# Kernel tuning notes

Measured on AMD Instinct MI355X. Metric: run time of the kernel, lower is better.

The kernel has to match this reference:

```python
import jax, jax.numpy as jnp
from jax import lax

D_MODEL = 1024
BATCH = 4
SEQ = 8192
DEPTH = 1

N_META = 16
HEAD_DIM = 64
SB_HEADS = D_MODEL // (2 * HEAD_DIM)
RW_HEADS = D_MODEL // (2 * HEAD_DIM)
SB_WIDTH = SB_HEADS * HEAD_DIM
RW_WIDTH = RW_HEADS * HEAD_DIM
DECAY_LORA = 64
AAA_LORA = 64
GATE_LORA = 128
RW_SHIFT_WIDTH = 3 * RW_WIDTH + DECAY_LORA + AAA_LORA + GATE_LORA
P_IN = 3 * SB_WIDTH + RW_SHIFT_WIDTH + 2 * D_MODEL
D_FF = -(-8 * D_MODEL // (3 * 256)) * 256
Q_BLOCK = 128
RMS_EPS = 1e-6
GN_EPS = 64e-5


def rms_norm(x, g):
    xf = x.astype(jnp.float32)
    y = xf * lax.rsqrt(jnp.mean(xf * xf, axis=-1, keepdims=True) + RMS_EPS)
    return (y * g.astype(jnp.float32)).astype(x.dtype)


def token_shift(p, mu):
    prev = jnp.pad(p, ((0, 0), (1, 0), (0, 0)))[:, :-1]
    return p + mu * (prev - p)


def sb_block(q_blk, q_pos, k, v):
    T = k.shape[2]
    z = jnp.einsum('bhqd,bhsd->bhqs', q_blk, k).astype(jnp.float32) * (HEAD_DIM ** -0.5)
    visible = jnp.arange(T)[None, :] < q_pos[:, None]
    neg_log_1m_beta = jnp.where(visible, jax.nn.softplus(z), 0.0)
    between = lax.cumsum(neg_log_1m_beta, axis=3, reverse=True) - neg_log_1m_beta
    weights = jnp.where(visible, jnp.exp(jax.nn.log_sigmoid(z) - between), 0.0)
    return jnp.einsum('bhqs,bhsd->bhqd', weights.astype(v.dtype), v)


def stick_breaking_attention(q, k, v):
    B, T, _ = q.shape
    S = T - N_META
    nb = S // Q_BLOCK
    to_heads = lambda t: t.reshape(B, T, SB_HEADS, HEAD_DIM).transpose(0, 2, 1, 3)
    q, k, v = to_heads(q), to_heads(k), to_heads(v)
    lead = sb_block(q[:, :, :N_META], jnp.arange(N_META), k, v)
    qb = q[:, :, N_META:].reshape(B, SB_HEADS, nb, Q_BLOCK, HEAD_DIM).transpose(2, 0, 1, 3, 4)
    starts = N_META + Q_BLOCK * jnp.arange(nb)
    body = lambda args: sb_block(args[0], args[1] + jnp.arange(Q_BLOCK), k, v)
    out = lax.map(body, (qb, starts))
    out = out.transpose(1, 2, 0, 3, 4).reshape(B, SB_HEADS, S, HEAD_DIM)
    o = jnp.concatenate([lead, out], axis=2)
    return o.transpose(0, 2, 1, 3).reshape(B, T, SB_WIDTH)


def rwkv7_scan(r, decay, k, v, kk, a):
    B, T, H, N = r.shape

    def step(S, inp):
        r_t, w_t, k_t, v_t, kk_t, a_t = inp
        sa = jnp.einsum('bhvk,bhk->bhv', S, -kk_t)
        S = (S * w_t[:, :, None, :] + sa[..., None] * (kk_t * a_t)[:, :, None, :]
             + v_t[..., None] * k_t[:, :, None, :])
        y = jnp.einsum('bhvk,bhk->bhv', S, r_t)
        return S, y

    xs = tuple(jnp.moveaxis(t, 1, 0) for t in (r, decay, k, v, kk, a))
    S0 = jnp.zeros((B, H, N, N), jnp.float32)
    _, ys = lax.scan(step, S0, xs)
    return jnp.moveaxis(ys, 0, 1)


def rwkv7_time_mix(r, k, v, xw, xa, xg, decay_up, decay_base, aaa_up, aaa_base, gate_up,
                   k_k, k_a, r_k, ln_gain, ln_bias):
    B, T, _ = r.shape
    f32 = jnp.float32
    heads = lambda t: t.astype(f32).reshape(B, T, RW_HEADS, HEAD_DIM)
    w_log = -jax.nn.softplus(-(decay_base + jnp.tanh(xw) @ decay_up)) - 0.5
    decay = jnp.exp(-jnp.exp(w_log.astype(f32)))
    a = jax.nn.sigmoid(aaa_base + xa @ aaa_up)
    g = jax.nn.sigmoid(xg) @ gate_up
    kk = heads(k * k_k)
    kk = kk / jnp.maximum(jnp.sqrt(jnp.sum(kk * kk, axis=-1, keepdims=True)), 1e-12)
    k = k * (1.0 + (a - 1.0) * k_a)
    rh, kh, vh, ah = heads(r), heads(k), heads(v), heads(a)
    y = rwkv7_scan(rh, heads(decay), kh, vh, kk, ah)
    mu = jnp.mean(y, axis=-1, keepdims=True)
    var = jnp.mean(jnp.square(y - mu), axis=-1, keepdims=True)
    y = ((y - mu) * lax.rsqrt(var + GN_EPS)).reshape(B, T, RW_WIDTH)
    y = y * ln_gain.astype(f32) + ln_bias.astype(f32)
    bonus = jnp.sum(rh * kh * r_k.astype(f32), axis=-1, keepdims=True) * vh
    y = (y + bonus.reshape(B, T, RW_WIDTH)) * g.astype(f32)
    return y.astype(r.dtype)


def setup_inputs(seed: int = 0) -> dict:
    key = jax.random.key(seed)
    ks = jax.random.split(key, 26)
    nrm = lambda k, shape, s: jax.random.normal(k, shape, jnp.float32) * s
    L = DEPTH
    return {
        'x': nrm(ks[0], (BATCH, SEQ, D_MODEL), 1.0),
        'meta_tokens': nrm(ks[1], (N_META, D_MODEL), 1.0),
        'norm_mix_pre': 1.0 + nrm(ks[2], (L, D_MODEL), 0.05),
        'norm_mix_post': 1.0 + nrm(ks[3], (L, D_MODEL), 0.05),
        'w_in': nrm(ks[4], (L, D_MODEL, P_IN), D_MODEL ** -0.5),
        'rw_shift_mu': jax.random.uniform(ks[5], (L, RW_SHIFT_WIDTH), jnp.float32),
        'rw_decay_up': nrm(ks[6], (L, DECAY_LORA, RW_WIDTH), 0.5 * DECAY_LORA ** -0.5),
        'rw_decay_base': jax.random.uniform(ks[7], (L, RW_WIDTH), jnp.float32, -6.0, -1.0),
        'rw_aaa_up': nrm(ks[8], (L, AAA_LORA, RW_WIDTH), AAA_LORA ** -0.5),
        'rw_aaa_base': nrm(ks[9], (L, RW_WIDTH), 0.1),
        'rw_gate_up': nrm(ks[10], (L, GATE_LORA, RW_WIDTH), GATE_LORA ** -0.5),
        'rw_k_k': 0.85 + nrm(ks[11], (L, RW_WIDTH), 0.1),
        'rw_k_a': 1.0 + nrm(ks[12], (L, RW_WIDTH), 0.1),
        'rw_r_k': nrm(ks[13], (L, RW_HEADS, HEAD_DIM), 0.1),
        'rw_ln_gain': 1.0 + nrm(ks[14], (L, RW_WIDTH), 0.05),
        'rw_ln_bias': nrm(ks[15], (L, RW_WIDTH), 0.02),
        'w_branch_sb': nrm(ks[16], (L, SB_WIDTH, D_MODEL), SB_WIDTH ** -0.5),
        'w_branch_rw': nrm(ks[17], (L, RW_WIDTH, D_MODEL), RW_WIDTH ** -0.5),
        'w_out': nrm(ks[18], (L, D_MODEL, D_MODEL), D_MODEL ** -0.5),
        'norm_ffn_pre': 1.0 + nrm(ks[19], (L, D_MODEL), 0.05),
        'norm_ffn_post': 1.0 + nrm(ks[20], (L, D_MODEL), 0.05),
        'w_ffn_gate': nrm(ks[21], (L, D_MODEL, D_FF), D_MODEL ** -0.5),
        'w_ffn_up': nrm(ks[22], (L, D_MODEL, D_FF), D_MODEL ** -0.5),
        'w_ffn_down': nrm(ks[23], (L, D_FF, D_MODEL), D_FF ** -0.5),
    }


def reference(x, meta_tokens, norm_mix_pre, norm_mix_post, w_in, rw_shift_mu, rw_decay_up,
              rw_decay_base, rw_aaa_up, rw_aaa_base, rw_gate_up, rw_k_k, rw_k_a, rw_r_k,
              rw_ln_gain, rw_ln_bias, w_branch_sb, w_branch_rw, w_out, norm_ffn_pre,
              norm_ffn_post, w_ffn_gate, w_ffn_up, w_ffn_down):
    B = x.shape[0]
    meta = jnp.broadcast_to(meta_tokens[None].astype(x.dtype), (B, N_META, D_MODEL))
    h = jnp.concatenate([meta, x], axis=1)
    cut = [3 * SB_WIDTH, 3 * SB_WIDTH + RW_SHIFT_WIDTH, 3 * SB_WIDTH + RW_SHIFT_WIDTH + D_MODEL]
    rw_cut = [RW_WIDTH, 2 * RW_WIDTH, 3 * RW_WIDTH, 3 * RW_WIDTH + DECAY_LORA,
              3 * RW_WIDTH + DECAY_LORA + AAA_LORA]
    for l in range(DEPTH):
        u = rms_norm(h, norm_mix_pre[l]) @ w_in[l]
        u_sb, u_rw, gate_sb, gate_rw = jnp.split(u, cut, axis=-1)
        sq, sk, sv = jnp.split(u_sb, 3, axis=-1)
        o_sb = stick_breaking_attention(sq, sk, sv)
        u_rw = token_shift(u_rw, rw_shift_mu[l])
        rr, rk, rv, rxw, rxa, rxg = jnp.split(u_rw, rw_cut, axis=-1)
        o_rw = rwkv7_time_mix(rr, rk, rv, rxw, rxa, rxg, rw_decay_up[l], rw_decay_base[l],
                              rw_aaa_up[l], rw_aaa_base[l], rw_gate_up[l], rw_k_k[l], rw_k_a[l],
                              rw_r_k[l], rw_ln_gain[l], rw_ln_bias[l])
        merged = (jax.nn.sigmoid(gate_sb) * (o_sb @ w_branch_sb[l])
                  + jax.nn.sigmoid(gate_rw) * (o_rw @ w_branch_rw[l]))
        h = h + rms_norm(merged @ w_out[l], norm_mix_post[l])
        f = rms_norm(h, norm_ffn_pre[l])
        f = (jax.nn.silu(f @ w_ffn_gate[l]) * (f @ w_ffn_up[l])) @ w_ffn_down[l]
        h = h + rms_norm(f, norm_ffn_post[l])
    return h[:, N_META:]
```

## Files before the change

### kernel.hip

```cpp
#include <hip/hip_runtime.h>
#include <hip/hip_cooperative_groups.h>
#include <cstdio>
#include <cstdint>
#include <type_traits>
namespace cg = cooperative_groups;

#ifndef MULTI_LAUNCH
#define MULTI_LAUNCH 0
#endif

typedef unsigned short bf16_t;
typedef short bf16x8 __attribute__((ext_vector_type(8)));
typedef float f32x4 __attribute__((ext_vector_type(4)));
typedef float f32x2 __attribute__((ext_vector_type(2)));
typedef unsigned u32x2 __attribute__((ext_vector_type(2)));
typedef unsigned u32x4 __attribute__((ext_vector_type(4)));
typedef _Float16 h16x2 __attribute__((ext_vector_type(2)));
typedef _Float16 h16x4 __attribute__((ext_vector_type(4)));
typedef _Float16 h16x8 __attribute__((ext_vector_type(8)));

constexpr int D = 1024, NB = 4, SEQ = 8192, NMETA = 16, T = SEQ + NMETA, TP = 8320, MP = NB * TP, MS = NB * SEQ;
constexpr int PIN = 5376, DFF = 2816, NH = 8, RWS = 1792;
constexpr float RMS_EPS = 1e-6f, GN_EPS = 64e-5f;

// ... 171 lines not shown
#pragma unroll
            for (int m = 0; m < 4; ++m)
#pragma unroll
                for (int n = 0; n < 2; ++n) acc[a][b][m][n] = (f32x4){0.f, 0.f, 0.f, 0.f};
    bf16x8 At[4][2], B0[2][2], B1[2][2];
    const char* cA = (const char*)Ag + (size_t)cur.pm * tstep; const char* cB = (const char*)Btg + (size_t)cur.pn * tstep;
    PG8_STAGE(PG8_SB(0, 0), cB, voffB); PG8_STAGE(PG8_SA(0, 0), cA, voffA); PG8_STAGE(PG8_SB(0, 1), cB + hstep, voffB); PG8_STAGE(PG8_SA(0, 1), cA + hstep, voffA);
    if (wr == 1) PG8_BAR;
    PG8_WAIT_V(4); PG8_BAR;
    PG8_STAGE(PG8_SB(1, 0), cB + kstep, voffB); PG8_STAGE(PG8_SA(1, 0), cA + kstep, voffA); PG8_STAGE(PG8_SB(1, 1), cB + hstep + kstep, voffB);
    PG8_WAIT_V(6); PG8_BAR;
    for (;;) {
        const bool has_next = S.next(ui + 1, nxt);
        if (has_next && nxt.pn >= pn_from) nxt.pn += pn_add;
        const char* nA = has_next ? (const char*)Ag + (size_t)nxt.pm * tstep : cA; const char* nB = has_next ? (const char*)Btg + (size_t)nxt.pn * tstep : cB;
        for (int t = 0; t < nt; t += 2) {
            const bool last = (t == nt - 2);
            const char* a1 = cA + (size_t)(t + 1) * kstep;
            const char* a2 = last ? nA : cA + (size_t)(t + 2) * kstep; const char* b2 = last ? nB : cB + (size_t)(t + 2) * kstep;
            const char* a3 = a2 + kstep; const char* b3 = b2 + kstep;
            PG8_LDB(B0, 0, 0); PG8_SCHED; PG8_LDA(At, 0, 0); PG8_STAGE(PG8_SA(1, 1), a1 + hstep, voffA);
            PG8_WAIT_L(8); PG8_BAR; PG8_WAIT_L(0); PG8_MMA(0, 0, At, B0); PG8_BAR; PG8_SCHED;
            PG8_LDB(B1, 0, 1); PG8_STAGE(PG8_SB(0, 0), b2, voffB);
            PG8_BAR; PG8_WAIT_L(0); PG8_MMA(0, 1, At, B1); PG8_BAR;
            PG8_LDA(At, 0, 1); PG8_STAGE(PG8_SA(0, 0), a2, voffA);
            PG8_BAR; PG8_WAIT_L(0); PG8_MMA(1, 0, At, B0); PG8_BAR; PG8_SCHED;
            PG8_STAGE(PG8_SB(0, 1), b2 + hstep, voffB);
            PG8_WAIT_V(6); PG8_BAR; PG8_MMA(1, 1, At, B1); PG8_BAR;
            PG8_LDB(B0, 1, 0); PG8_SCHED; PG8_LDA(At, 1, 0); PG8_STAGE(PG8_SA(0, 1), a2 + hstep, voffA);
            PG8_WAIT_L(8); PG8_BAR; PG8_WAIT_L(0); PG8_MMA(0, 0, At, B0); PG8_BAR; PG8_SCHED;
            PG8_LDB(B1, 1, 1); PG8_STAGE(PG8_SB(1, 0), b3, voffB);
            PG8_BAR; PG8_WAIT_L(0); PG8_MMA(0, 1, At, B1); PG8_BAR;
            PG8_LDA(At, 1, 1); PG8_STAGE(PG8_SA(1, 0), a3, voffA);
            PG8_BAR; PG8_WAIT_L(0); PG8_MMA(1, 0, At, B0); PG8_BAR; PG8_SCHED;
            PG8_STAGE(PG8_SB(1, 1), b3 + hstep, voffB);
            PG8_WAIT_V(6); PG8_BAR; PG8_MMA(1, 1, At, B1); PG8_BAR;
        }
        {
            const int brow = cur.pm * BM, bcol = cur.pn * BM;
#pragma unroll
            for (int ai = 0; ai < 2; ++ai)
#pragma unroll
                for (int m = 0; m < 4; ++m) {
                    E.row(brow + ai * HALF + wr * 64 + m * 16 + fr, bcol + wc * 32, fq, acc[ai][0][m][0], acc[ai][0][m][1], acc[ai][1][m][0], acc[ai][1][m][1]);
                    asm volatile("" ::: "memory");
                }
        }
        if (!has_next) break;
#pragma unroll
        for (int a = 0; a < 2; ++a)
#pragma unroll
            for (int b = 0; b < 2; ++b)
#pragma unroll
                for (int m = 0; m < 4; ++m)
#pragma unroll
                    for (int n = 0; n < 2; ++n) acc[a][b][m][n] = (f32x4){0.f, 0.f, 0.f, 0.f};
        cur = nxt; cA = nA; cB = nB; ++ui;
    }
    PG8_WAIT_V(0);
    if (wr == 0) PG8_BAR;
    PG8_BAR;
#undef PG8_SA
#undef PG8_SB
#undef PG8_STAGE
#undef PG8_LDA
#undef PG8_LDB
#undef PG8_MMA
#undef PG8_WAIT_V
#undef PG8_WAIT_L
#undef PG8_BAR
#undef PG8_SCHED
}

template <bool PERM_> struct EpiInProj {
    static constexpr bool PERM = PERM_;
    bf16_t* qkv; _Float16* urw; bf16_t* gates;
    __device__ __forceinline__ void one(int row, int col, const f32x4& v) const {
        if (col < 1536) {
            const int which = col >> 9, hc = col & 511, h = hc >> 6, d = hc & 63, b = row / TP, t = row - b * TP;
            const float s = which == 0 ? 0.125f : 1.0f;
            u32x2 w; w.x = pk_bf16(v[0] * s, v[1] * s); w.y = pk_bf16(v[2] * s, v[3] * s);
            *(u32x2*)(qkv + (size_t)which * (QKV_ONE / 2) + ((size_t)(b * NH + h) * TP + t) * 64 + d) = w;
        } else if (col < 3328) {
            h16x4 o; o[0] = (_Float16)v[0]; o[1] = (_Float16)v[1]; o[2] = (_Float16)v[2]; o[3] = (_Float16)v[3];
            *(h16x4*)(urw + (size_t)row * RWS + (col - 1536)) = o;
        } else {
            const int b = row / TP, t = row - b * TP;
            if (t >= NMETA && t < T) {
                u32x2 w; w.x = pk_bf16(sigmoidf_(v[0]), sigmoidf_(v[1])); w.y = pk_bf16(sigmoidf_(v[2]), sigmoidf_(v[3]));
                *(u32x2*)(gates + (size_t)(b * SEQ + t - NMETA) * 2048 + (col - 3328)) = w;
            }
        }
    }
    __device__ __forceinline__ void half(int row, int col32, int fq, const f32x4& v0, const f32x4& v1) const {
        if constexpr (PERM_) {
            const int col = col32 + 8 * fq, b = row / TP, t = row - b * TP;
            if (col < 1536) {
                const int which = col >> 9, hc = col & 511, h = hc >> 6, d = hc & 63;
                const float s = which == 0 ? 0.125f : 1.0f;
                u32x4 w; w.x = pk_bf16(v0[0] * s, v0[1] * s); w.y = pk_bf16(v0[2] * s, v0[3] * s); w.z = pk_bf16(v1[0] * s, v1[1] * s); w.w = pk_bf16(v1[2] * s, v1[3] * s);
                *(u32x4*)(qkv + (size_t)which * (QKV_ONE / 2) + ((size_t)(b * NH + h) * TP + t) * 64 + d) = w;
            } else if (t >= NMETA && t < T) {
                u32x4 w; w.x = pk_bf16(sigmoidf_(v0[0]), sigmoidf_(v0[1])); w.y = pk_bf16(sigmoidf_(v0[2]), sigmoidf_(v0[3]));
                w.z = pk_bf16(sigmoidf_(v1[0]), sigmoidf_(v1[1])); w.w = pk_bf16(sigmoidf_(v1[2]), sigmoidf_(v1[3]));
                *(u32x4*)(gates + (size_t)(b * SEQ + t - NMETA) * 2048 + (col - 3328)) = w;
            }
        } else {
            if (col32 >= 1536 && col32 < 3072) {
                const int c = col32 - 1536, pos = (c & ~63) + fq * 16 + ((c & 63) >> 4) * 4;
                h16x8 o;
#pragma unroll
                for (int j = 0; j < 4; ++j) { o[j] = (_Float16)v0[j]; o[4 + j] = (_Float16)v1[j]; }
                *(h16x8*)(urw + (size_t)row * RWS + pos) = o;
            } else { one(row, col32 + 4 * fq, v0); one(row, col32 + 16 + 4 * fq, v1); }
        }
    }
    __device__ __forceinline__ void row(int r, int col32, int fq, const f32x4& a00, const f32x4& a01, const f32x4& a10, const f32x4& a11) const { half(r, col32, fq, a00, a01); half(r, col32 + HALF, fq, a10, a11); }
};
__device__ __forceinline__ void bf8_to_f(const u32x4& g, float (&f)[8]) {
#pragma unroll
    for (int i = 0; i < 4; ++i) { f[2 * i] = __uint_as_float(g[i] << 16); f[2 * i + 1] = __uint_as_float(g[i] & 0xffff0000u); }
}
struct EpiBranch1 {
    static constexpr bool PERM = true;
    bf16_t* t1; const bf16_t* gates;
    __device__ __forceinline__ void half(int row, int col32, int fq, const f32x4& v0, const f32x4& v1) const {
        const int col = col32 + 8 * fq;
        float g[8]; bf8_to_f(*(const u32x4*)(gates + (size_t)row * 2048 + col), g);
        u32x4 w; w.x = pk_bf16(v0[0] * g[0], v0[1] * g[1]); w.y = pk_bf16(v0[2] * g[2], v0[3] * g[3]); w.z = pk_bf16(v1[0] * g[4], v1[1] * g[5]); w.w = pk_bf16(v1[2] * g[6], v1[3] * g[7]);
        *(u32x4*)(t1 + (size_t)row * D + col) = w;
    }
    __device__ __forceinline__ void row(int r, int col32, int fq, const f32x4& a00, const f32x4& a01, const f32x4& a10, const f32x4& a11) const { half(r, col32, fq, a00, a01); half(r, col32 + HALF, fq, a10, a11); }
};
struct EpiBranch2 {
    static constexpr bool PERM = true;
    const bf16_t* t1; const bf16_t* gates; bf16_t* m;
    __device__ __forceinline__ void half(int row, int col32, int fq, const f32x4& v0, const f32x4& v1) const {
        const int col = col32 + 8 * fq;
        float g[8], a[8]; bf8_to_f(*(const u32x4*)(gates + (size_t)row * 2048 + 1024 + col), g); bf8_to_f(*(const u32x4*)(t1 + (size_t)row * D + col), a);
        u32x4 w; w.x = pk_bf16(a[0] + v0[0] * g[0], a[1] + v0[1] * g[1]); w.y = pk_bf16(a[2] + v0[2] * g[2], a[3] + v0[3] * g[3]);
        w.z = pk_bf16(a[4] + v1[0] * g[4], a[5] + v1[1] * g[5]); w.w = pk_bf16(a[6] + v1[2] * g[6], a[7] + v1[3] * g[7]);
        *(u32x4*)(m + (size_t)row * D + col) = w;
    }
    __device__ __forceinline__ void row(int r, int col32, int fq, const f32x4& a00, const f32x4& a01, const f32x4& a10, const f32x4& a11) const { half(r, col32, fq, a00, a01); half(r, col32 + HALF, fq, a10, a11); }
};
struct EpiF32 {
    static constexpr bool PERM = true;
    float* o;
    __device__ __forceinline__ void row(int r, int col32, int fq, const f32x4& a00, const f32x4& a01, const f32x4& a10, const f32x4& a11) const {
        float* q = o + (size_t)r * D + col32 + 8 * fq;
        *(f32x4*)q = a00; *(f32x4*)(q + 4) = a01; *(f32x4*)(q + HALF) = a10; *(f32x4*)(q + HALF + 4) = a11;
    }
};
struct EpiGU {
    static constexpr bool PERM = true;
    bf16_t* act;
    __device__ __forceinline__ void row(int r, int col32, int fq, const f32x4& g0, const f32x4& g1, const f32x4& u0, const f32x4& u1) const {
        float o[8];
#pragma unroll
        for (int j = 0; j < 4; ++j) { o[j] = g0[j] * sigmoidf_(g0[j]) * u0[j]; o[4 + j] = g1[j] * sigmoidf_(g1[j]) * u1[j]; }
        u32x4 w; w.x = pk_bf16(o[0], o[1]); w.y = pk_bf16(o[2], o[3]); w.z = pk_bf16(o[4], o[5]); w.w = pk_bf16(o[6], o[7]);
        const int pn = col32 >> 8, cin = (col32 & 255) + 8 * fq;
        *(u32x4*)(act + (size_t)r * DFF + pn * 128 + cin) = w;
    }
};

__device__ __forceinline__ void transpose_tile(const float* __restrict__ src, int K, int N, bf16_t* __restrict__ dst, int ldd, int koff, int mode, int tile) {
    float* scr = (float*)smem;
    const int ntn = N / 128, kb = tile / ntn, nb = tile % ntn, k0 = kb * 64, n0 = nb * 128, tid = threadIdx.x;
    f32x4 v[4];
#pragma unroll
    for (int i = 0; i < 4; ++i) { const int idx = tid + 512 * i, kk = idx >> 5, n4 = idx & 31; v[i] = *(const f32x4*)(src + (size_t)(k0 + kk) * N + n0 + n4 * 4); }
#pragma unroll
    for (int i = 0; i < 4; ++i) { const int idx = tid + 512 * i, kk = idx >> 5, n4 = idx & 31;
#pragma unroll
        for (int c = 0; c < 4; ++c) scr[kk * 129 + n4 * 4 + c] = v[i][c]; }
    __syncthreads();
#pragma unroll
    for (int i = 0; i < 2; ++i) {
        const int o = tid + 512 * i, n = o >> 3, kc = (o & 7) * 8;
        u32x4 w;
        w.x = pk_bf16(scr[(kc + 0) * 129 + n], scr[(kc + 1) * 129 + n]); w.y = pk_bf16(scr[(kc + 2) * 129 + n], scr[(kc + 3) * 129 + n]);
        w.z = pk_bf16(scr[(kc + 4) * 129 + n], scr[(kc + 5) * 129 + n]); w.w = pk_bf16(scr[(kc + 6) * 129 + n], scr[(kc + 7) * 129 + n]);
        const int f = n0 + n;
        const int drow = mode == 0 ? f : ((f >> 7) * 256 + (mode == 2 ? 128 : 0) + (f & 127));
        *(u32x4*)(dst + (size_t)drow * ldd + koff + k0 + kc) = w;
    }
    __syncthreads();
}

__device__ __forceinline__ void phase0(const Params& p) {
    unsigned char* ws = p.ws;
    if (blockIdx.x == 0 && threadIdx.x < 64) ((unsigned*)(ws + WS_CTL))[threadIdx.x] = 0u;
    constexpr int J0 = 16 * 42, J1 = 8 * 8, J3 = 16 * 8, J4 = 16 * 22, J6 = 44 * 8, J7 = 4, J9 = 8;
    constexpr int NT = J0 + 2 * J1 + J3 + 2 * J4 + J6 + 2 * J7 + J9;
    constexpr int NR = MP / 32;
    for (int it = blockIdx.x; it < NT + NR; it += gridDim.x) {
        if (it >= NR) {
            int r = it - NR;
            if (r < J0) { transpose_tile(p.in[4], D, PIN, (bf16_t*)(ws + WS_WIN), D, 0, 0, r); continue; } r -= J0;
            if (r < J1) { transpose_tile(p.in[16], 512, D, (bf16_t*)(ws + WS_WSB), 512, 0, 0, r); continue; } r -= J1;
            if (r < J1) { transpose_tile(p.in[17], 512, D, (bf16_t*)(ws + WS_WRW), 512, 0, 0, r); continue; } r -= J1;
            if (r < J3) { transpose_tile(p.in[18], D, D, (bf16_t*)(ws + WS_WOUT), D, 0, 0, r); continue; } r -= J3;
            if (r < J4) { transpose_tile(p.in[21], D, DFF, (bf16_t*)(ws + WS_WGU), D, 0, 1, r); continue; } r -= J4;
            if (r < J4) { transpose_tile(p.in[22], D, DFF, (bf16_t*)(ws + WS_WGU), D, 0, 2, r); continue; } r -= J4;
            if (r < J6) { transpose_tile(p.in[23], DFF, D, (bf16_t*)(ws + WS_WD), DFF, 0, 0, r); continue; } r -= J6;
            if (r < J7) { transpose_tile(p.in[6], 64, 512, (bf16_t*)(ws + WS_WL), 256, 0, 0, r); continue; } r -= J7;
            if (r < J7) { transpose_tile(p.in[8], 64, 512, (bf16_t*)(ws + WS_WL), 256, 64, 0, r); continue; } r -= J7;
            transpose_tile(p.in[10], 128, 512, (bf16_t*)(ws + WS_WL), 256, 128, 0, r);
        } else {
            const int lane = threadIdx.x & 63, row0 = it * 32 + (threadIdx.x >> 6) * 4;
            f32x4 v[4][4];
#pragma unroll
            for (int r = 0; r < 4; ++r) {
                const int row = row0 + r, b = row / TP, t = row - b * TP;
                const float* src = t < NMETA ? p.in[1] + (size_t)t * D : p.in[0] + ((size_t)b * SEQ + (t < T ? t - NMETA : 0)) * D;
#pragma unroll
                for (int j = 0; j < 4; ++j) v[r][j] = *(const f32x4*)(src + 4 * lane + 256 * j);
            }
            f32x4 g[4];
#pragma unroll
            for (int j = 0; j < 4; ++j) g[j] = *(const f32x4*)(p.in[2] + 4 * lane + 256 * j);
#pragma unroll
            for (int r = 0; r < 4; ++r) {
                const int row = row0 + r, b = row / TP, t = row - b * TP;
                float ss = 0.f;
#pragma unroll
                for (int j = 0; j < 4; ++j) ss += (v[r][j][0] * v[r][j][0] + v[r][j][1] * v[r][j][1]) + (v[r][j][2] * v[r][j][2] + v[r][j][3] * v[r][j][3]);
                const float rs = t < T ? rsqrtf(wave_sum(ss) * (1.0f / D) + RMS_EPS) : 0.f;
                bf16_t* orow = (bf16_t*)(ws + O_A0) + (size_t)row * D;
#pragma unroll
                for (int j = 0; j < 4; ++j) {
                    u32x2 w; w.x = pk_bf16(v[r][j][0] * rs * g[j][0], v[r][j][1] * rs * g[j][1]); w.y = pk_bf16(v[r][j][2] * rs * g[j][2], v[r][j][3] * rs * g[j][3]);
                    *(u32x2*)(orow + 4 * lane + 256 * j) = w;
                }
            }
        }
    }
}

__device__ __forceinline__ void phase1(const Params& p) {
    unsigned char* ws = p.ws;
    EpiInProj<false> epi{(bf16_t*)(ws + R_QKV), (_Float16*)(ws + R_URW), (bf16_t*)p.out};
    gemm_phase((const bf16_t*)(ws + O_A0), (const bf16_t*)(ws + WS_WIN), D, MP / BM, 7, epi, (int)gridDim.x, (int)blockIdx.x, 0, 6);
}

constexpr int SI_R = 0, SI_W = 1, SI_K = 2, SI_V = 3, SI_KK = 4, SI_B = 5;
constexpr int ALD = 264;
constexpr int P2_WLS = 64 * ALD * 2;
constexpr int P2_MU = P2_WLS;
constexpr int P2_AL = P2_MU + 1024;
__device__ __forceinline__ void phase2_main(const Params& p) {
    unsigned char* ws = p.ws;
    const int tid = threadIdx.x, wave = tid >> 6, lane = tid & 63, fr = lane & 15, fq = lane >> 4;
    const int h = blockIdx.x & 7, nslot = (gridDim.x >> 3) * 8, slot = (blockIdx.x >> 3) * 8 + wave;
    const _Float16* urw = (const _Float16*)(ws + R_URW);
    const float* mu = p.in[5];
    bf16_t* WLs = (bf16_t*)smem;
    float* mus = (float*)(smem + P2_MU);
    bf16_t* Al = (bf16_t*)(smem + P2_AL) + wave * (16 * ALD);
    __syncthreads();
    {
        const bf16_t* WL = (const bf16_t*)(ws + WS_WL) + (size_t)h * 64 * 256;
#pragma unroll
        for (int i = 0; i < 4; ++i) { const int idx = tid + 512 * i, row = idx >> 5, c16 = idx & 31; *(u32x4*)(WLs + row * ALD + c16 * 8) = *(const u32x4*)(WL + row * 256 + c16 * 8); }
        if (tid < 256) mus[tid] = mu[1536 + tid];
    }
    __syncthreads();
    if (blockIdx.x >= nslot) return;
    _Float16* SI = (_Float16*)(ws + R_SI);
    bf16_t* G = (bf16_t*)(ws + R_G);
    constexpr size_t SIE = (size_t)MP * 512;
#pragma unroll 1
    for (int g = slot; g < NB * 514; g += nslot) {
        const int ub = g / 514, ui = g - ub * 514, row0 = ub * TP + ui * 16;
        {
            const int half = lane >> 5, pc = (lane & 31) * 8;
            const float sA = pc < 64 ? 2.f : 1.f, sC = pc < 64 ? -1.f : 0.f;
            const bool lin = pc >= 64 && pc < 128;
            const f32x4 mA = *(const f32x4*)(mu + 1536 + pc), mB = *(const f32x4*)(mu + 1536 + pc + 4);
            h16x8 c[8], pv[8];
#pragma unroll
            for (int q = 0; q < 8; ++q) {
                const int rowa = row0 + 2 * q + half, ta = rowa % TP;
                const _Float16* cur = urw + (size_t)rowa * RWS + 1536 + pc;
                c[q] = *(const h16x8*)cur;
                pv[q] = *(const h16x8*)(ta > 0 ? cur - RWS : cur);
            }
#pragma unroll
            for (int q = 0; q < 8; ++q) {
                const int ta = (row0 + 2 * q + half) % TP;
                float o[8];
#pragma unroll
                for (int e = 0; e < 8; ++e) {
                    const float cf = (float)c[q][e], pf = ta > 0 ? (float)pv[q][e] : 0.f;
                    const float xs = cf + (e < 4 ? mA[e & 3] : mB[e & 3]) * (pf - cf);
                    const float sg = __builtin_amdgcn_rcpf(1.0f + __expf(-sA * xs));
                    o[e] = lin ? xs : sA * sg + sC;
                }
                u32x4 w; w.x = pk_bf16(o[0], o[1]); w.y = pk_bf16(o[2], o[3]); w.z = pk_bf16(o[4], o[5]); w.w = pk_bf16(o[6], o[7]);
                *(u32x4*)(Al + (2 * q + half) * ALD + pc) = w;
            }
        }
        asm volatile("s_waitcnt lgkmcnt(0)" ::: "memory");
        __builtin_amdgcn_wave_barrier();
        f32x4 acc[4];
// ... 214 lines not shown
    } else {
        const int rl = wave * 4 + (lane >> 4), sub = lane & 15;
        const bool odd_lane = lane & 1; const int yoff = (lane & 1) * 16 + rl;
        f32x4 S = {0.f, 0.f, 0.f, 0.f};
        __syncthreads();
        for (int c = 0; c < SC_NC; ++c) {
            const float* buf = (const float*)(smem + (c & 1) * SC_BUF);
            float* yb = (float*)(smem + SC_YOFF + (c & 1) * SC_YBUF);
            const float* bp = buf + sub * 4;
#define SC_LD(arr, s) (*(const f32x4*)(bp + (arr) * SC_ARR + (s) * 64))
            f32x4 r1 = SC_LD(0, 0), w1 = SC_LD(1, 0), k1 = SC_LD(2, 0), q1 = SC_LD(3, 0), n1 = SC_LD(4, 0);
            f32x4 r2 = SC_LD(0, 1), w2 = SC_LD(1, 1), k2 = SC_LD(2, 1), g2 = SC_LD(3, 1), n2 = SC_LD(4, 1);
            float v1 = buf[SC_VOFF + rl], v2 = buf[SC_VOFF + 16 + rl];
            f32x2 cf = *(const f32x2*)(buf + SC_COFF);
#pragma unroll
            for (int pr = 0; pr < SC_TC / 2; ++pr) {
                const int sn = 2 * pr + 2;
                const f32x4 r1n = SC_LD(0, sn), w1n = SC_LD(1, sn), k1n = SC_LD(2, sn), q1n = SC_LD(3, sn), n1n = SC_LD(4, sn);
                const f32x4 r2n = SC_LD(0, sn + 1), w2n = SC_LD(1, sn + 1), k2n = SC_LD(2, sn + 1), g2n = SC_LD(3, sn + 1), n2n = SC_LD(4, sn + 1);
                const float v1n = buf[SC_VOFF + sn * 16 + rl], v2n = buf[SC_VOFF + (sn + 1) * 16 + rl];
                const f32x2 cfn = *(const f32x2*)(buf + SC_COFF + (pr + 1) * 2);
                __builtin_amdgcn_sched_barrier(0x7);
                float d1 = dot4(S, q1), e2 = dot4(S, g2);
                const f32x4 t1 = S * w1 + v1 * k1;
                reduce16x2(d1, e2);
                const float d2 = e2 + v1 * cf[0] - d1 * cf[1];
                const f32x4 S1 = t1 + d1 * n1;
                const f32x4 S2 = (S1 * w2 + v2 * k2) + d2 * n2;
                float y1 = dot4(S1, r1), y2 = dot4(S2, r2);
                y1 += dppf<0xB1>(y1); y2 += dppf<0xB1>(y2);
                float yz = odd_lane ? y2 : y1;
                yz += dppf<0x122>(yz); yz += dppf<0x124>(yz); yz += dppf<0x128>(yz);
                yb[(2 * pr) * 16 + yoff] = yz;
                S = S2;
                r1 = r1n; w1 = w1n; k1 = k1n; q1 = q1n; n1 = n1n; r2 = r2n; w2 = w2n; k2 = k2n; g2 = g2n; n2 = n2n; v1 = v1n; v2 = v2n; cf = cfn;
            }
#undef SC_LD
            __syncthreads();
        }
    }
}

constexpr int KLD = 72;
__device__ __forceinline__ void attn_unit(const Params& p, int unit) {
    unsigned char* ws = p.ws;
    const int qt = unit % 65, bh = unit / 65, b = bh >> 3, h = bh & 7;
    const int tid = threadIdx.x, wave = tid >> 6, lane = tid & 63, fr = lane & 15, fq = lane >> 4;
    const bf16_t* Q = (const bf16_t*)(ws + R_QKV) + (size_t)bh * TP * 64;
    const bf16_t* Kg = Q + QKV_ONE / 2;
    const bf16_t* Vg = Q + QKV_ONE;
    bf16_t* slots = (bf16_t*)smem;
    constexpr int SLOT = 2 * 64 * KLD;
    volatile int* flags = (volatile int*)(smem + 2 * SLOT * 2);
    const int t0 = qt * 128, tq = t0 + wave * 16 + fr;
    bf16x8 qf[2];
    qf[0] = *(const bf16x8*)(Q + (size_t)tq * 64 + fq * 8);
    qf[1] = *(const bf16x8*)(Q + (size_t)tq * 64 + 32 + fq * 8);
    float qs = 0.f;
#pragma unroll
    for (int s = 0; s < 2; ++s)
#pragma unroll
        for (int e = 0; e < 8; ++e) { const float f = bf2f((unsigned short)qf[s][e]); qs += f * f; }
    qs += __shfl_xor(qs, 16); qs += __shfl_xor(qs, 32);
    const f32x4 km4 = *(const f32x4*)((const float*)(ws + WS_CTL) + 16 + bh * 4);
    const float kmax = sqrtf(fmaxf(fmaxf(km4[0], km4[1]), fmaxf(km4[2], km4[3])));
    const float zb = sqrtf(qs) * kmax * 1.0001f + 88.0f;
    float Arow = 0.f;
    f32x4 O[4];
#pragma unroll
    for (int nd = 0; nd < 4; ++nd) O[nd] = (f32x4){0.f, 0.f, 0.f, 0.f};
    const int key = tid >> 3, dc = (tid & 7) * 8, half = wave >> 2;
    auto tile_store = [&](int blk, const u32x4& kv, const u32x4& vv) {
        bf16_t* Ks_ = slots + (blk & 1) * SLOT; bf16_t* Vt_ = Ks_ + 64 * KLD;
        *(u32x4*)(Ks_ + key * KLD + dc) = kv;
#pragma unroll
        for (int e = 0; e < 4; ++e) { Vt_[(dc + 2 * e) * KLD + key] = (bf16_t)(vv[e] & 0xffffu); Vt_[(dc + 2 * e + 1) * KLD + key] = (bf16_t)(vv[e] >> 16); }
    };
    const int ktop = qt * 2 + 1;
    {
        const u32x4 k0 = *(const u32x4*)(Kg + (size_t)(ktop * 64 + key) * 64 + dc), v0 = *(const u32x4*)(Vg + (size_t)(ktop * 64 + key) * 64 + dc);
        __syncthreads();
        tile_store(ktop, k0, v0);
    }
    u32x4 kvv = *(const u32x4*)(Kg + (size_t)((ktop - 1) * 64 + key) * 64 + dc);
    u32x4 vvv = *(const u32x4*)(Vg + (size_t)((ktop - 1) * 64 + key) * 64 + dc);
    for (int kt = ktop; kt >= 0; --kt) {
        const int kb = kt - 1 + half;
        const bool done = __all(Arow > zb) || kb < 0;
        if (lane == 0) flags[wave] = done ? 1 : 0;
        __syncthreads();
        int alld = 1;
#pragma unroll
        for (int w = 0; w < 8; ++w) alld &= flags[w];
        if (alld) break;
        if (kt >= 1) {
            tile_store(kt - 1, kvv, vvv);
            if (kt >= 2) {
                kvv = *(const u32x4*)(Kg + (size_t)((kt - 2) * 64 + key) * 64 + dc);
                vvv = *(const u32x4*)(Vg + (size_t)((kt - 2) * 64 + key) * 64 + dc);
            }
        }
        asm volatile("s_waitcnt lgkmcnt(0)" ::: "memory");
        __builtin_amdgcn_s_barrier();
        if (kb < 0) continue;
        const bf16_t* Ks = slots + (kb & 1) * SLOT; const bf16_t* Vt = Ks + 64 * KLD;
        f32x4 z[4];
#pragma unroll
        for (int n = 0; n < 4; ++n) {
            z[n] = (f32x4){0.f, 0.f, 0.f, 0.f};
#pragma unroll
            for (int s = 0; s < 2; ++s) {
                const bf16x8 kf = *(const bf16x8*)(Ks + (n * 16 + fr) * KLD + s * 32 + fq * 8);
                z[n] = __builtin_amdgcn_mfma_f32_16x16x32_bf16(kf, qf[s], z[n], 0, 0, 0);
            }
        }
        float sp[4][4], lt[4], ex[4], sg[4];
#pragma unroll
        for (int n = 0; n < 4; ++n) {
#pragma unroll
            for (int j = 0; j < 4; ++j) { const int s = kb * 64 + n * 16 + fq * 4 + j; sp[n][j] = s < tq ? softplusf_(z[n][j]) : 0.f; }
            sp[n][2] += sp[n][3]; sp[n][1] += sp[n][2]; sp[n][0] += sp[n][1];
            lt[n] = sp[n][0];
            const float a = __shfl_xor(lt[n], 16), pr = lt[n] + a, c = __shfl_xor(pr, 32);
            ex[n] = fq == 3 ? 0.f : (fq == 2 ? a : (fq == 1 ? c : a + c));
            sg[n] = pr + c;
        }
        float nsuf[4]; nsuf[3] = 0.f; nsuf[2] = sg[3]; nsuf[1] = nsuf[2] + sg[2]; nsuf[0] = nsuf[1] + sg[1];
        float wgt[4][4];
#pragma unroll
        for (int n = 0; n < 4; ++n)
#pragma unroll
            for (int j = 0; j < 4; ++j) {
                const int s = kb * 64 + n * 16 + fq * 4 + j;
                const float C = Arow + nsuf[n] + ex[n] + sp[n][j];
                wgt[n][j] = s < tq ? __expf(z[n][j] - C) : 0.f;
            }
        Arow += nsuf[0] + sg[0];
#pragma unroll
        for (int ks = 0; ks < 2; ++ks) {
            u32x4 pw; pw.x = pk_bf16(wgt[2 * ks][0], wgt[2 * ks][1]); pw.y = pk_bf16(wgt[2 * ks][2], wgt[2 * ks][3]);
            pw.z = pk_bf16(wgt[2 * ks + 1][0], wgt[2 * ks + 1][1]); pw.w = pk_bf16(wgt[2 * ks + 1][2], wgt[2 * ks + 1][3]);
            const bf16x8 pf = __builtin_bit_cast(bf16x8, pw);
#pragma unroll
            for (int nd = 0; nd < 4; ++nd) {
                u32x4 vw;
                const u32x2 v0 = *(const u32x2*)(Vt + (nd * 16 + fr) * KLD + (2 * ks) * 16 + fq * 4);
                const u32x2 v1 = *(const u32x2*)(Vt + (nd * 16 + fr) * KLD + (2 * ks + 1) * 16 + fq * 4);
                vw.x = v0.x; vw.y = v0.y; vw.z = v1.x; vw.w = v1.y;
                O[nd] = __builtin_amdgcn_mfma_f32_16x16x32_bf16(pf, __builtin_bit_cast(bf16x8, vw), O[nd], 0, 0, 0);
            }
        }
    }
    __syncthreads();
    bf16_t* osb = (bf16_t*)(ws + O_OSB);
#pragma unroll
    for (int j = 0; j < 4; ++j) {
        const int t = t0 + wave * 16 + fq * 4 + j;
        if (t >= NMETA && t < T) {
#pragma unroll
            for (int nd = 0; nd < 4; ++nd) osb[(size_t)(b * SEQ + t - NMETA) * 512 + h * 64 + nd * 16 + fr] = (bf16_t)(pk_bf16(O[nd][j], 0.f) & 0xffffu);
        }
    }
}

constexpr int N_SCAN = 128, N_ATTN = 32 * 65;
__device__ __forceinline__ void sub_barrier(unsigned* ctr, unsigned target, bool arrive) {
    asm volatile("s_waitcnt vmcnt(0)" ::: "memory");
    __syncthreads();
    if (threadIdx.x == 0) {
        if (arrive) { __builtin_amdgcn_fence(__ATOMIC_RELEASE, "agent"); asm volatile("s_waitcnt vmcnt(0)" ::: "memory"); (void)xb_add(ctr, 1u); }
        unsigned sp = 0u;
        while (xb_ld(ctr) < target) { __builtin_amdgcn_s_sleep(2); if (++sp > (1u << 22)) break; }
        __builtin_amdgcn_fence(__ATOMIC_ACQUIRE, "agent");
        asm volatile("s_waitcnt vmcnt(0)" ::: "memory");
    }
    __syncthreads();
}
__device__ __forceinline__ void phase3(const Params& p) {
    unsigned char* ws = p.ws;
    unsigned* ctl = (unsigned*)(ws + WS_CTL);
    const int nother = (int)gridDim.x - N_SCAN;
    if ((int)blockIdx.x < N_SCAN) {
        scan_unit(p, blockIdx.x);
    } else {
        EpiInProj<true> epi{(bf16_t*)(ws + R_QKV), (_Float16*)(ws + R_URW), (bf16_t*)p.out};
        gemm_phase((const bf16_t*)(ws + O_A0), (const bf16_t*)(ws + WS_WIN), D, MP / BM, 14, epi, nother, (int)blockIdx.x - N_SCAN, 6, 7);
        sub_barrier(ctl + 256, (unsigned)nother, true);
        for (int it = (int)blockIdx.x - N_SCAN; it < 128; it += nother) phase2_kmax(p, it);
        sub_barrier(ctl + 320, (unsigned)nother, true);
    }
    sub_barrier(ctl + 320, (unsigned)nother, false);
    volatile int* slot = (volatile int*)(smem + 131072 - 16);
    for (;;) {
        __syncthreads();
        if (threadIdx.x == 0) *slot = (int)atomicAdd(ctl, 1u);
        __syncthreads();
        const int u = *slot;
        if (u >= N_ATTN) break;
        attn_unit(p, u);
    }
}

__device__ __forceinline__ void phase3c(const Params& p) {
    unsigned char* ws = p.ws;
    const _Float16* SI = (const _Float16*)(ws + R_SI);
    constexpr size_t SIE = (size_t)MP * 512;
    const bf16_t* Y = (const bf16_t*)(ws + O_Y);
    const bf16_t* G = (const bf16_t*)(ws + R_G);
    bf16_t* orw = (bf16_t*)(ws + O_ORW);
    const int tid = threadIdx.x, sub = tid & 15;
    constexpr int U = 4;
    for (int it = blockIdx.x; it < 32 * 64; it += gridDim.x) {
        const int bh = it >> 6, c4 = it & 63, b = bh >> 3, h = bh & 7;
        const int c = h * 64 + sub * 4;
        const f32x4 gain = *(const f32x4*)(p.in[14] + c), bias = *(const f32x4*)(p.in[15] + c), rk = *(const f32x4*)(p.in[13] + c);
        u32x2 yb2[U]; f32x4 y[U]; h16x4 r4[U], k4[U], v4[U]; u32x2 g2[U];
#pragma unroll
        for (int u = 0; u < U; ++u) {
            const int t = NMETA + (c4 * U + u) * 32 + (tid >> 4);
            const size_t base = ((size_t)bh * TP + t) * 64 + sub * 4;
            const size_t pbase = ((size_t)bh * TP + t) * 64 + (sub & 3) * 16 + (sub >> 2) * 4;
            yb2[u] = *(const u32x2*)(Y + base);
            r4[u] = *(const h16x4*)(SI + SI_R * SIE + pbase); k4[u] = *(const h16x4*)(SI + SI_K * SIE + pbase); v4[u] = *(const h16x4*)(SI + SI_V * SIE + base);
            g2[u] = *(const u32x2*)(G + pbase);
        }
#pragma unroll
        for (int u = 0; u < U; ++u) {
            const int t = NMETA + (c4 * U + u) * 32 + (tid >> 4);
            y[u][0] = __uint_as_float(yb2[u].x << 16); y[u][1] = __uint_as_float(yb2[u].x & 0xffff0000u); y[u][2] = __uint_as_float(yb2[u].y << 16); y[u][3] = __uint_as_float(yb2[u].y & 0xffff0000u);
            const float mean = reduce16((y[u][0] + y[u][1]) + (y[u][2] + y[u][3])) * (1.0f / 64.0f);
            const f32x4 dy = y[u] - mean;
            const float var = reduce16((dy[0] * dy[0] + dy[1] * dy[1]) + (dy[2] * dy[2] + dy[3] * dy[3])) * (1.0f / 64.0f);
            const float rs = rsqrtf(var + GN_EPS);
            float bs = 0.f;
#pragma unroll
            for (int j = 0; j < 4; ++j) bs += (float)r4[u][j] * (float)k4[u][j] * rk[j];
            bs = reduce16(bs);
            const float gg[4] = {__uint_as_float(g2[u].x << 16), __uint_as_float(g2[u].x & 0xffff0000u), __uint_as_float(g2[u].y << 16), __uint_as_float(g2[u].y & 0xffff0000u)};
            float o[4];
#pragma unroll
            for (int j = 0; j < 4; ++j) o[j] = (dy[j] * rs * gain[j] + bias[j] + bs * (float)v4[u][j]) * gg[j];
            u32x2 w; w.x = pk_bf16(o[0], o[1]); w.y = pk_bf16(o[2], o[3]);
            *(u32x2*)(orw + (size_t)(b * SEQ + t - NMETA) * 512 + c) = w;
        }
    }
}

__device__ __forceinline__ void phase4(const Params& p) {
    unsigned char* ws = p.ws;
    EpiBranch1 e1{(bf16_t*)(ws + O_T1), (const bf16_t*)p.out};
    EpiBranch2 e2{(const bf16_t*)(ws + O_T1), (const bf16_t*)p.out, (bf16_t*)(ws + O_M)};
    gemm_phase((const bf16_t*)(ws + O_OSB), (const bf16_t*)(ws + WS_WSB), 512, MS / BM, D / BM, e1);
    gemm_phase((const bf16_t*)(ws + O_ORW), (const bf16_t*)(ws + WS_WRW), 512, MS / BM, D / BM, e2);
}
__device__ __forceinline__ void phase5(const Params& p) {
    unsigned char* ws = p.ws;
    EpiF32 e{(float*)(ws + O_P)};
    gemm_phase((const bf16_t*)(ws + O_M), (const bf16_t*)(ws + WS_WOUT), D, MS / BM, D / BM, e);
}
__device__ __forceinline__ void phase6(const Params& p) {
    unsigned char* ws = p.ws;
    const int lane = threadIdx.x & 63;
    f32x4 g1[4], g2[4];
#pragma unroll
    for (int j = 0; j < 4; ++j) { g1[j] = *(const f32x4*)(p.in[3] + 4 * lane + 256 * j); g2[j] = *(const f32x4*)(p.in[19] + 4 * lane + 256 * j); }
    for (int it = blockIdx.x; it < MS / 16; it += gridDim.x) {
        const int row0 = it * 16 + (threadIdx.x >> 6) * 2;
        f32x4 v[2][4], x[2][4];
#pragma unroll
        for (int r = 0; r < 2; ++r)
#pragma unroll
            for (int j = 0; j < 4; ++j) {
                v[r][j] = *(const f32x4*)((const float*)(ws + O_P) + (size_t)(row0 + r) * D + 4 * lane + 256 * j);
                x[r][j] = *(const f32x4*)(p.in[0] + (size_t)(row0 + r) * D + 4 * lane + 256 * j);
            }
#pragma unroll
        for (int r = 0; r < 2; ++r) {
            const int row = row0 + r;
            float ss = 0.f;
#pragma unroll
            for (int j = 0; j < 4; ++j) ss += (v[r][j][0] * v[r][j][0] + v[r][j][1] * v[r][j][1]) + (v[r][j][2] * v[r][j][2] + v[r][j][3] * v[r][j][3]);
            const float rs = rsqrtf(wave_sum(ss) * (1.0f / D) + RMS_EPS);
            float s2 = 0.f;
#pragma unroll
            for (int j = 0; j < 4; ++j) {
                v[r][j] = x[r][j] + v[r][j] * rs * g1[j];
                *(f32x4*)(p.out + (size_t)row * D + 4 * lane + 256 * j) = v[r][j];
                s2 += (v[r][j][0] * v[r][j][0] + v[r][j][1] * v[r][j][1]) + (v[r][j][2] * v[r][j][2] + v[r][j][3] * v[r][j][3]);
            }
            const float rs2 = rsqrtf(wave_sum(s2) * (1.0f / D) + RMS_EPS);
            bf16_t* fr_ = (bf16_t*)(ws + O_F) + (size_t)row * D;
#pragma unroll
            for (int j = 0; j < 4; ++j) {
                u32x2 w; w.x = pk_bf16(v[r][j][0] * rs2 * g2[j][0], v[r][j][1] * rs2 * g2[j][1]); w.y = pk_bf16(v[r][j][2] * rs2 * g2[j][2], v[r][j][3] * rs2 * g2[j][3]);
                *(u32x2*)(fr_ + 4 * lane + 256 * j) = w;
            }
        }
    }
}
__device__ __forceinline__ void phase7(const Params& p) {
    unsigned char* ws = p.ws;
    EpiGU e{(bf16_t*)(ws + O_ACT)};
    gemm_phase((const bf16_t*)(ws + O_F), (const bf16_t*)(ws + WS_WGU), D, MS / BM, 2 * DFF / BM, e);
}
__device__ __forceinline__ void phase8(const Params& p) {
    unsigned char* ws = p.ws;
    EpiF32 e{(float*)(ws + O_DN)};
    gemm_phase((const bf16_t*)(ws + O_ACT), (const bf16_t*)(ws + WS_WD), DFF, MS / BM, D / BM, e);
}
__device__ __forceinline__ void phase9(const Params& p) {
    unsigned char* ws = p.ws;
    const int lane = threadIdx.x & 63;
    f32x4 g[4];
#pragma unroll
    for (int j = 0; j < 4; ++j) g[j] = *(const f32x4*)(p.in[20] + 4 * lane + 256 * j);
    for (int it = blockIdx.x; it < MS / 16; it += gridDim.x) {
        const int row0 = it * 16 + (threadIdx.x >> 6) * 2;
        f32x4 v[2][4], h1[2][4];
#pragma unroll
        for (int r = 0; r < 2; ++r)
#pragma unroll
            for (int j = 0; j < 4; ++j) {
                v[r][j] = *(const f32x4*)((const float*)(ws + O_DN) + (size_t)(row0 + r) * D + 4 * lane + 256 * j);
                h1[r][j] = *(const f32x4*)(p.out + (size_t)(row0 + r) * D + 4 * lane + 256 * j);
            }
#pragma unroll
        for (int r = 0; r < 2; ++r) {
            float ss = 0.f;
#pragma unroll
            for (int j = 0; j < 4; ++j) ss += (v[r][j][0] * v[r][j][0] + v[r][j][1] * v[r][j][1]) + (v[r][j][2] * v[r][j][2] + v[r][j][3] * v[r][j][3]);
            const float rs = rsqrtf(wave_sum(ss) * (1.0f / D) + RMS_EPS);
#pragma unroll
            for (int j = 0; j < 4; ++j) *(f32x4*)(p.out + (size_t)(row0 + r) * D + 4 * lane + 256 * j) = h1[r][j] + v[r][j] * rs * g[j];
        }
    }
}

constexpr int N_PHASES = 11;
__device__ __forceinline__ void run_phase(const Params& p, int ph) {
    switch (ph) {
        case 0: phase0(p); break;
        case 1: phase1(p); break;
        case 2: phase2(p); break;
        case 3: phase3(p); break;
        case 4: phase3c(p); break;
        case 5: phase4(p); break;
        case 6: phase5(p); break;
        case 7: phase6(p); break;
        case 8: phase7(p); break;
        case 9: phase8(p); break;
        default: phase9(p); break;
    }
}

#if MULTI_LAUNCH
template <int PH> __global__ void __launch_bounds__(512) fwd_phase(Params p) { run_phase(p, PH); }
#else
__global__ void __launch_bounds__(512) fwd_mega(Params p) {
    cg::grid_group grid = cg::this_grid();
    volatile LAS unsigned* st = (volatile LAS unsigned*)(smem + 131072);
    if (threadIdx.x == 0) { st[0] = 0u; st[1] = 0u; }
    __syncthreads();
    const XcdBarrier xb = xcd_barrier_post((unsigned*)(p.ws + WS_BAR), st);
    if (p.out == nullptr) grid.sync();
    phase0(p); xcd_barrier(xb); phase1(p); xcd_barrier(xb); phase2(p); xcd_barrier(xb); phase3(p); xcd_barrier(xb); phase3c(p); xcd_barrier(xb);
    phase4(p); xcd_barrier(xb); phase5(p); xcd_barrier(xb); phase6(p); xcd_barrier(xb); phase7(p); xcd_barrier(xb); phase8(p); xcd_barrier(xb); phase9(p);
}
#endif

extern "C" void kernel_launch(void* const* d_in, const int* in_sizes, int n_in, void* d_out, int out_size, void* d_ws, size_t ws_size, hipStream_t stream) {
    static int grid = 0;
    if (grid == 0) {
        if (n_in != 24 || out_size != MS * D || ws_size < WS_END) { fprintf(stderr, "kernel_launch: unexpected shapes (n_in %d out %d ws %zu need %zu)\n", n_in, out_size, ws_size, (size_t)WS_END); grid = -1; return; }
        int dev = 0, cus = 0, per_cu = 0;
        (void)hipGetDevice(&dev);
        (void)hipDeviceGetAttribute(&cus, hipDeviceAttributeMultiprocessorCount, dev);
#if MULTI_LAUNCH
        per_cu = 1;
#else
        (void)hipFuncSetAttribute((const void*)fwd_mega, hipFuncAttributeMaxDynamicSharedMemorySize, LDS_BYTES);
        (void)hipOccupancyMaxActiveBlocksPerMultiprocessor(&per_cu, (const void*)fwd_mega, 512, LDS_BYTES);
        if (per_cu < 1) { fprintf(stderr, "kernel_launch: occupancy query says %d blocks per CU\n", per_cu); per_cu = 1; }
        if (per_cu > 1) per_cu = 1;
#endif
        grid = cus * per_cu;
        if (grid <= N_SCAN) { fprintf(stderr, "kernel_launch: grid %d too small (needs more than %d workgroups)\n", grid, N_SCAN); grid = -1; return; }
    }
    if (grid < 0) return;
    Params p{};
    for (int i = 0; i < 24; ++i) p.in[i] = (const float*)d_in[i];
    p.out = (float*)d_out; p.ws = (unsigned char*)d_ws;
#if MULTI_LAUNCH
#define LP(PH) do { (void)hipFuncSetAttribute((const void*)fwd_phase<PH>, hipFuncAttributeMaxDynamicSharedMemorySize, LDS_BYTES); hipLaunchKernelGGL(fwd_phase<PH>, dim3(grid), dim3(512), LDS_BYTES, stream, p); } while (0)
    LP(0); LP(1); LP(2); LP(3); LP(4); LP(5); LP(6); LP(7); LP(8); LP(9); LP(10);
#undef LP
#else
    if (hipMemsetAsync(d_ws, 0, WS_CTL_BYTES, stream) != hipSuccess) { fprintf(stderr, "kernel_launch: hipMemsetAsync of the control words failed\n"); return; }
    void* args[] = {&p};
    hipError_t e = hipLaunchCooperativeKernel((const void*)fwd_mega, dim3(grid), dim3(512), args, LDS_BYTES, stream);
    if (e != hipSuccess) fprintf(stderr, "cooperative launch failed: %s (grid %d)\n", hipGetErrorString(e), grid);
#endif
}
```

Before: 1.960 ms.

## Store out-proj and FFN-down results as bf16 and coalesce attention output writes

The w_out and FFN-down GEMM epilogues now write bf16 intermediates instead of fp32, and the following norm phases read and widen them. This halves the bytes written and read for those two intermediates. The stick-breaking attention output is first staged through shared memory so each thread stores 16-byte vectors instead of scattered 2-byte writes. The cost is an extra LDS round trip and barrier in attention, plus rounding the pre-norm activations to bf16, which slightly changes numerics.

```diff
diff --git a/kernel.hip b/kernel.hip
--- a/kernel.hip
+++ b/kernel.hip
@@ -347,6 +347,17 @@
         *(f32x4*)q = a00; *(f32x4*)(q + 4) = a01; *(f32x4*)(q + HALF) = a10; *(f32x4*)(q + HALF + 4) = a11;
     }
 };
+struct EpiBf16 {
+    static constexpr bool PERM = true;
+    bf16_t* o;
+    __device__ __forceinline__ void row(int r, int col32, int fq, const f32x4& a00, const f32x4& a01, const f32x4& a10, const f32x4& a11) const {
+        bf16_t* q = o + (size_t)r * D + col32 + 8 * fq;
+        u32x4 w0, w1;
+        w0.x = pk_bf16(a00[0], a00[1]); w0.y = pk_bf16(a00[2], a00[3]); w0.z = pk_bf16(a01[0], a01[1]); w0.w = pk_bf16(a01[2], a01[3]);
+        w1.x = pk_bf16(a10[0], a10[1]); w1.y = pk_bf16(a10[2], a10[3]); w1.z = pk_bf16(a11[0], a11[1]); w1.w = pk_bf16(a11[2], a11[3]);
+        *(u32x4*)q = w0; *(u32x4*)(q + HALF) = w1;
+    }
+};
 struct EpiGU {
     static constexpr bool PERM = true;
     bf16_t* act;
@@ -867,14 +878,17 @@
         }
     }
     __syncthreads();
+    bf16_t* Ot = (bf16_t*)smem;
+#pragma unroll
+    for (int j = 0; j < 4; ++j)
+#pragma unroll
+        for (int nd = 0; nd < 4; ++nd) Ot[(wave * 16 + fq * 4 + j) * KLD + nd * 16 + fr] = (bf16_t)(pk_bf16(O[nd][j], 0.f) & 0xffffu);
+    __syncthreads();
     bf16_t* osb = (bf16_t*)(ws + O_OSB);
 #pragma unroll
-    for (int j = 0; j < 4; ++j) {
-        const int t = t0 + wave * 16 + fq * 4 + j;
-        if (t >= NMETA && t < T) {
-#pragma unroll
-            for (int nd = 0; nd < 4; ++nd) osb[(size_t)(b * SEQ + t - NMETA) * 512 + h * 64 + nd * 16 + fr] = (bf16_t)(pk_bf16(O[nd][j], 0.f) & 0xffffu);
-        }
+    for (int i = 0; i < 2; ++i) {
+        const int idx = tid + 512 * i, r = idx >> 3, pc8 = (idx & 7) * 8, t = t0 + r;
+        if (t >= NMETA && t < T) *(u32x4*)(osb + (size_t)(b * SEQ + t - NMETA) * 512 + h * 64 + pc8) = *(const u32x4*)(Ot + r * KLD + pc8);
     }
 }
 
@@ -970,7 +984,7 @@
 }
 __device__ __forceinline__ void phase5(const Params& p) {
     unsigned char* ws = p.ws;
-    EpiF32 e{(float*)(ws + O_P)};
+    EpiBf16 e{(bf16_t*)(ws + O_P)};
     gemm_phase((const bf16_t*)(ws + O_M), (const bf16_t*)(ws + WS_WOUT), D, MS / BM, D / BM, e);
 }
 __device__ __forceinline__ void phase6(const Params& p) {
@@ -986,7 +1000,8 @@
         for (int r = 0; r < 2; ++r)
 #pragma unroll
             for (int j = 0; j < 4; ++j) {
-                v[r][j] = *(const f32x4*)((const float*)(ws + O_P) + (size_t)(row0 + r) * D + 4 * lane + 256 * j);
+                { const u32x2 pb2 = *(const u32x2*)((const bf16_t*)(ws + O_P) + (size_t)(row0 + r) * D + 4 * lane + 256 * j);
+                  v[r][j] = (f32x4){__uint_as_float(pb2.x << 16), __uint_as_float(pb2.x & 0xffff0000u), __uint_as_float(pb2.y << 16), __uint_as_float(pb2.y & 0xffff0000u)}; }
                 x[r][j] = *(const f32x4*)(p.in[0] + (size_t)(row0 + r) * D + 4 * lane + 256 * j);
             }
 #pragma unroll
@@ -1020,7 +1035,7 @@
 }
 __device__ __forceinline__ void phase8(const Params& p) {
     unsigned char* ws = p.ws;
-    EpiF32 e{(float*)(ws + O_DN)};
+    EpiBf16 e{(bf16_t*)(ws + O_DN)};
     gemm_phase((const bf16_t*)(ws + O_ACT), (const bf16_t*)(ws + WS_WD), DFF, MS / BM, D / BM, e);
 }
 __device__ __forceinline__ void phase9(const Params& p) {
@@ -1036,7 +1051,8 @@
         for (int r = 0; r < 2; ++r)
 #pragma unroll
             for (int j = 0; j < 4; ++j) {
-                v[r][j] = *(const f32x4*)((const float*)(ws + O_DN) + (size_t)(row0 + r) * D + 4 * lane + 256 * j);
+                { const u32x2 db2 = *(const u32x2*)((const bf16_t*)(ws + O_DN) + (size_t)(row0 + r) * D + 4 * lane + 256 * j);
+                  v[r][j] = (f32x4){__uint_as_float(db2.x << 16), __uint_as_float(db2.x & 0xffff0000u), __uint_as_float(db2.y << 16), __uint_as_float(db2.y & 0xffff0000u)}; }
                 h1[r][j] = *(const f32x4*)(p.out + (size_t)(row0 + r) * D + 4 * lane + 256 * j);
             }
 #pragma unroll
```

Measured after the change: 1.926 ms. About the same (-1.7%).
